# Optimization experiments

Measured on AMD Instinct MI355X. Metric: run time of the kernel, lower is better.

## Reference

```python
"""Hybrid decoder trunk: DEPTH layers of a Hymba-style parallel-head-group block.

Each layer is macaron-style:
  x += 0.5 * g0 * SwiGLU(adaRMSNorm0(x))
  x += g1 * W_out[ concat( DilatedAttn(h1), ShortGatedConv(h1) ) ],  h1 = adaRMSNorm1(x)
  x += 0.5 * g2 * SwiGLU(adaRMSNorm2(x))
where adaRMSNorm_i(x) = RMSNorm(x) * (1 + scale_i(c)) + shift_i(c) and (shift, scale, gate)
come from a per-layer linear map of silu(c).
One combined input projection feeds both mixers: q|k|v for the attention head group and
B|C|u for the short-conv channel group.
Dilated attention (LongNet mixture of dilations, causal, NoPE, QK-norm): every attention
head evaluates three branches (window, dilation) in {(128,1),(512,4),(2048,16)}; query t
attends to t, t-d, t-2d, ... down to t-window (keys gathered by stride via a residue-class
reshape, then a banded 128-block sliding window). Branch outputs are combined with weights
proportional to their softmax denominators.
Short conv: y = B * conv3(C * u), causal depthwise width-3 convolution over positions.

Inputs:  x (BATCH, SEQ, D_MODEL), c (BATCH, D_MODEL), stacked per-layer weights.
Output:  (BATCH, SEQ, D_MODEL).
"""
import jax, jax.numpy as jnp
from jax import lax

D_MODEL = 1024
BATCH = 4
SEQ = 8192
DEPTH = 2

ATTN_WIDTH = D_MODEL // 2
HEAD_DIM = 64
N_ATTN_HEADS = ATTN_WIDTH // HEAD_DIM
CONV_WIDTH = D_MODEL - ATTN_WIDTH
CONV_K = 3
DILATED_BRANCHES = ((128, 1), (512, 4), (2048, 16))
BLOCK = 128
D_FF = 2816
N_SUB = 3
N_MOD = 3
IN_COLS = 3 * ATTN_WIDTH + 3 * CONV_WIDTH
EPS = 1e-6
NEG = -1e30


def _rmsnorm(x, g):
    xf = x.astype(jnp.float32)
    y = xf * lax.rsqrt(jnp.mean(xf * xf, axis=-1, keepdims=True) + EPS)
    return (y * g.astype(jnp.float32)).astype(x.dtype)


def _band_attention(q, k, v, span):
    """Causal sliding window over a (strided) sequence: query i sees keys i-span..i.
    q, k, v: (N, L, H, hd), L a multiple of BLOCK, span <= BLOCK.
    Returns normalised output (N, L, H, hd) and log softmax denominator (N, L, H) in f32."""
    n, L, h, hd = q.shape
    nb = L // BLOCK
    qb = q.reshape(n, nb, BLOCK, h, hd)
    kb = k.reshape(n, nb, BLOCK, h, hd)
    vb = v.reshape(n, nb, BLOCK, h, hd)
    zk = jnp.zeros_like(kb[:, :1])
    k2 = jnp.concatenate([jnp.concatenate([zk, kb[:, :-1]], axis=1), kb], axis=2)
    v2 = jnp.concatenate([jnp.concatenate([zk, vb[:, :-1]], axis=1), vb], axis=2)
    s = jnp.einsum('nbqhd,nbkhd->nbhqk', qb, k2).astype(jnp.float32) * (hd ** -0.5)
    qi = jnp.arange(BLOCK)[:, None] + BLOCK
    kj = jnp.arange(2 * BLOCK)[None, :]
    dist = qi - kj
    band = (dist >= 0) & (dist <= span)
    blk = jnp.arange(nb)[:, None, None]
    mask = band[None] & ((blk > 0) | (kj[None] >= BLOCK))
    s = jnp.where(mask[None, :, None], s, NEG)
    m = jnp.max(s, axis=-1, keepdims=True)
    p = jnp.exp(s - m)
    l = jnp.sum(p, axis=-1, keepdims=True)
    o = jnp.einsum('nbhqk,nbkhd->nbqhd', (p / l).astype(v.dtype), v2)
    lse = (m + jnp.log(l))[..., 0]
    return o.reshape(n, L, h, hd), lse.transpose(0, 1, 3, 2).reshape(n, L, h)


def _dilated_branch(q, k, v, window, dilation):
    """Query t attends to t - j*dilation, j = 0..window/dilation. Keys gathered by stride:
    positions t = m*dilation + r are regrouped by residue r, giving a dense sliding window
    on each strided subsequence."""
    b, s, h, hd = q.shape
    L = s // dilation
    Lp = -(-L // BLOCK) * BLOCK

    def to_res(t):
        t = t.reshape(b, L, dilation, h, hd).transpose(0, 2, 1, 3, 4).reshape(b * dilation, L, h, hd)
        return jnp.pad(t, ((0, 0), (0, Lp - L), (0, 0), (0, 0)))

    o, lse = _band_attention(to_res(q), to_res(k), to_res(v), window // dilation)
    o = o[:, :L].reshape(b, dilation, L, h, hd).transpose(0, 2, 1, 3, 4).reshape(b, s, h, hd)
    lse = lse[:, :L].reshape(b, dilation, L, h).transpose(0, 2, 1, 3).reshape(b, s, h)
    return o, lse


def _dilated_attention(q, k, v):
    outs, lses = [], []
    for window, dilation in DILATED_BRANCHES:
        o, lse = _dilated_branch(q, k, v, window, dilation)
        outs.append(o)
        lses.append(lse)
    wts = jax.nn.softmax(jnp.stack(lses, axis=-1), axis=-1)
    return jnp.einsum('bshr,rbshd->bshd', wts.astype(q.dtype), jnp.stack(outs, axis=0))


def _short_conv(u, w, bias):
    """Causal depthwise conv, width CONV_K: y[t] = sum_k w[k] u[t-CONV_K+1+k]."""
    y = lax.conv_general_dilated(
        u, w[:, None, :].astype(u.dtype), window_strides=(1,),
        padding=((CONV_K - 1, 0),), dimension_numbers=('NWC', 'WIO', 'NWC'),
        feature_group_count=u.shape[-1])
    return y + bias


def _swiglu(h, w1, w2):
    g, up = jnp.split(h @ w1, 2, axis=-1)
    return (jax.nn.silu(g) * up) @ w2


def _mixer(h, w_in, q_g, k_g, conv_w, conv_b, w_out):
    b, s, _ = h.shape
    A, C = ATTN_WIDTH, CONV_WIDTH
    proj = h @ w_in
    q, k, v, gb, gc, u = jnp.split(proj, [A, 2 * A, 3 * A, 3 * A + C, 3 * A + 2 * C], axis=-1)
    q = _rmsnorm(q.reshape(b, s, N_ATTN_HEADS, HEAD_DIM), q_g)
    k = _rmsnorm(k.reshape(b, s, N_ATTN_HEADS, HEAD_DIM), k_g)
    v = v.reshape(b, s, N_ATTN_HEADS, HEAD_DIM)
    y_attn = _dilated_attention(q, k, v).reshape(b, s, A)
    y_conv = gb * _short_conv(gc * u, conv_w, conv_b)
    return jnp.concatenate([y_attn, y_conv], axis=-1) @ w_out


def setup_inputs(seed: int = 0) -> dict:
    key = jax.random.key(seed)
    ks = jax.random.split(key, 14)
    D = D_MODEL
    nrm = jax.random.normal
    return {
        "x": nrm(ks[0], (BATCH, SEQ, D), jnp.float32),
        "c": nrm(ks[1], (BATCH, D), jnp.float32),
        "w_ada": nrm(ks[2], (DEPTH, D, N_SUB * N_MOD * D), jnp.float32) * (0.5 * D ** -0.5),
        "b_ada": nrm(ks[3], (DEPTH, N_SUB * N_MOD * D), jnp.float32) * 0.02,
        "norm_g": 1.0 + 0.02 * nrm(ks[4], (DEPTH, N_SUB, D), jnp.float32),
        "w_in": nrm(ks[5], (DEPTH, D, IN_COLS), jnp.float32) * D ** -0.5,
        "q_norm_g": 1.0 + 0.02 * nrm(ks[6], (DEPTH, HEAD_DIM), jnp.float32),
        "k_norm_g": 1.0 + 0.02 * nrm(ks[7], (DEPTH, HEAD_DIM), jnp.float32),
        "conv_w": nrm(ks[8], (DEPTH, CONV_K, CONV_WIDTH), jnp.float32) * CONV_K ** -0.5,
        "conv_b": nrm(ks[9], (DEPTH, CONV_WIDTH), jnp.float32) * 0.02,
        "w_out": nrm(ks[10], (DEPTH, D, D), jnp.float32) * D ** -0.5,
        "ffn_w1": nrm(ks[11], (DEPTH, 2, D, 2 * D_FF), jnp.float32) * D ** -0.5,
        "ffn_w2": nrm(ks[12], (DEPTH, 2, D_FF, D), jnp.float32) * D_FF ** -0.5,
    }


def reference(x, c, w_ada, b_ada, norm_g, w_in, q_norm_g, k_norm_g, conv_w, conv_b,
              w_out, ffn_w1, ffn_w2):
    b = x.shape[0]
    for layer in range(DEPTH):
        mod = (jax.nn.silu(c) @ w_ada[layer] + b_ada[layer]).reshape(b, N_SUB, N_MOD, D_MODEL)
        shift = mod[:, :, 0, None, :]
        scale = mod[:, :, 1, None, :]
        gate = mod[:, :, 2, None, :]

        def ada(z, i):
            return _rmsnorm(z, norm_g[layer, i]) * (1.0 + scale[:, i]) + shift[:, i]

        x = x + 0.5 * gate[:, 0] * _swiglu(ada(x, 0), ffn_w1[layer, 0], ffn_w2[layer, 0])
        x = x + gate[:, 1] * _mixer(ada(x, 1), w_in[layer], q_norm_g[layer], k_norm_g[layer],
                                    conv_w[layer], conv_b[layer], w_out[layer])
        x = x + 0.5 * gate[:, 2] * _swiglu(ada(x, 2), ffn_w1[layer, 1], ffn_w2[layer, 1])
    return x
```

## Files before the change

kernel.hip:

```cpp
#include <hip/hip_runtime.h>
#include <hip/hip_cooperative_groups.h>
#include <cstdio>
#include <cstdint>
namespace cg = cooperative_groups;
namespace pg8 {
#define PG8_LAS __attribute__((address_space(3)))
typedef unsigned short bf16_t;
typedef short bf16x8 __attribute__((ext_vector_type(8)));
typedef float f32x4 __attribute__((ext_vector_type(4)));
typedef unsigned u32x4 __attribute__((ext_vector_type(4)));
constexpr int BM = 256, BK = 64, HALF = 128, HTB = HALF * BK * 2  , STAGE_BYTES = 8 * HTB, NXCD = 8, WGM = 8;

__host__ __device__ __forceinline__ int lds_byte(int r, int c) { const int st = (r >> 4) * 2 + (c >> 5), rr = r & 15, cc = c & 31, ob = rr * 64 + cc * 2; return st * 1024 + (ob ^ (((ob >> 9) & 1) << 5)); }
__host__ __device__ __forceinline__ void stage_rc(int b, int& R, int& C) { const int st = b / 1024, sb = b % 1024, swz = sb ^ (((sb >> 9) & 1) << 5); R = (st >> 1) * 16 + swz / 64; C = (st & 1) * 32 + (swz % 64) / 2; }
__host__ __device__ __forceinline__ int perm32(int rho) { const int n = rho >> 4, i = rho & 15; return 8 * (i >> 2) + 4 * n + (i & 3); }

struct Unit { int pm, pn; };
struct Gemm { const bf16_t* A; const bf16_t* Bt; int M, N, K; };

struct StaticOrder {
    int nM, nN, nwg, G, c;
    __host__ __device__ void init(int M, int N, int G_, int c_) { nM = M / BM; nN = N / BM; nwg = nM * nN; G = G_; c = c_; }
    __host__ __device__ bool next(int i, Unit& u) const {
        const long L = (long)i * G + c; if (L >= nwg) return false;
// ... 9 lines not shown
__device__ __forceinline__ unsigned cvt_pk_bf16(float lo, float hi) { typedef float f2 __attribute__((ext_vector_type(2))); typedef __bf16 b2 __attribute__((ext_vector_type(2)));
    f2 v = {lo, hi}; b2 b = __builtin_convertvector(v, b2); return __builtin_bit_cast(unsigned, b); }
__device__ __forceinline__ float silu_f(float g) { return g * __builtin_amdgcn_rcpf(1.0f + __builtin_amdgcn_exp2f(-1.4426950408889634f * g)); }

struct EpiSwiglu {
    static constexpr bool PERM = true, AFTER_DRAIN = false;
    bf16_t* O; int ldc;
    __device__ __forceinline__ void operator()(const f32x4 (&acc)[2][2][4][2], const Unit& u, int wr, int wc, int fr, int fq) const {
        const int row0 = u.pm * BM + wr * 64 + fr, col0 = u.pn * HALF + wc * 32 + 8 * fq;
#pragma unroll
        for (int ai = 0; ai < 2; ++ai)
#pragma unroll
            for (int m = 0; m < 4; ++m) {
                const f32x4 g0 = acc[ai][0][m][0], g1 = acc[ai][0][m][1], u0 = acc[ai][1][m][0], u1 = acc[ai][1][m][1];
                u32x4 w;
                w.x = cvt_pk_bf16(silu_f(g0[0]) * u0[0], silu_f(g0[1]) * u0[1]); w.y = cvt_pk_bf16(silu_f(g0[2]) * u0[2], silu_f(g0[3]) * u0[3]);
                w.z = cvt_pk_bf16(silu_f(g1[0]) * u1[0], silu_f(g1[1]) * u1[1]); w.w = cvt_pk_bf16(silu_f(g1[2]) * u1[2], silu_f(g1[3]) * u1[3]);
                *(u32x4*)(O + (size_t)(row0 + ai * HALF + m * 16) * ldc + col0) = w;
            }
    }
};
struct EpiWin {
    static constexpr bool PERM = true, AFTER_DRAIN = false;
    bf16_t* O; int ldc; const float* qg; const float* kg; float qscale;
    __device__ __forceinline__ void operator()(const f32x4 (&acc)[2][2][4][2], const Unit& u, int wr, int wc, int fr, int fq) const {
        const int row0 = u.pm * BM + wr * 64 + fr, col0 = u.pn * BM + wc * 64 + 8 * fq;
        const int kind = u.pn < 2 ? 1 : (u.pn < 4 ? 2 : 0);
        f32x4 gv[2][2];
#pragma unroll
        for (int bj = 0; bj < 2; ++bj)
#pragma unroll
            for (int n = 0; n < 2; ++n) gv[bj][n] = kind ? *(const f32x4*)((kind == 1 ? qg : kg) + 32 * bj + 8 * fq + 4 * n) : (f32x4){1.f, 1.f, 1.f, 1.f};
        const float ks = kind == 1 ? qscale : 1.0f;
#pragma unroll
        for (int ai = 0; ai < 2; ++ai)
#pragma unroll
            for (int m = 0; m < 4; ++m) {
                float rs = 1.0f;
                if (kind) {
                    float ss = 0.f;
#pragma unroll
                    for (int bj = 0; bj < 2; ++bj)
#pragma unroll
                        for (int n = 0; n < 2; ++n) { const f32x4 x = acc[ai][bj][m][n]; ss += (x[0] * x[0] + x[1] * x[1]) + (x[2] * x[2] + x[3] * x[3]); }
                    ss += __shfl_xor(ss, 16); ss += __shfl_xor(ss, 32);
                    rs = ks * __builtin_amdgcn_rsqf(ss * (1.0f / 64.0f) + 1e-6f);
                }
                bf16_t* rowp = O + (size_t)(row0 + ai * HALF + m * 16) * ldc + col0;
#pragma unroll
                for (int bj = 0; bj < 2; ++bj) {
                    const f32x4 v0 = acc[ai][bj][m][0] * (gv[bj][0] * rs), v1 = acc[ai][bj][m][1] * (gv[bj][1] * rs);
                    u32x4 w; w.x = cvt_pk_bf16(v0[0], v0[1]); w.y = cvt_pk_bf16(v0[2], v0[3]); w.z = cvt_pk_bf16(v1[0], v1[1]); w.w = cvt_pk_bf16(v1[2], v1[3]);
                    *(u32x4*)(rowp + 32 * bj) = w;
                }
            }
    }
};
struct EpiResid {
    static constexpr bool PERM = false, AFTER_DRAIN = false;
    const float* xin; float* out; const float* gate; int gate_bstride; int rows_per_batch_shift; float gs;
    __device__ __forceinline__ void operator()(const f32x4 (&acc)[2][2][4][2], const Unit& u, int wr, int wc, int fr, int fq) const {
        const int b = (u.pm * BM) >> rows_per_batch_shift;
        const float* gp = gate + (size_t)b * gate_bstride;
        const int row0 = u.pm * BM + wr * 64 + fr, col0 = u.pn * BM + wc * 32 + 4 * fq;
        f32x4 gv[2][2];
#pragma unroll
        for (int bj = 0; bj < 2; ++bj)
#pragma unroll
            for (int n = 0; n < 2; ++n) gv[bj][n] = *(const f32x4*)(gp + col0 + bj * HALF + n * 16) * gs;
#pragma unroll
        for (int ai = 0; ai < 2; ++ai)
// ... 128 lines not shown
#define LAS __attribute__((address_space(3)))
typedef unsigned short bf16_t;
typedef short bf16x8 __attribute__((ext_vector_type(8)));
typedef short s16x4 __attribute__((ext_vector_type(4)));
typedef float f32x4 __attribute__((ext_vector_type(4)));
typedef float f32x16 __attribute__((ext_vector_type(16)));
typedef unsigned u32x4 __attribute__((ext_vector_type(4)));
typedef unsigned u32x2 __attribute__((ext_vector_type(2)));
constexpr int DM = 1024, NB = 4, SEQ = 8192, DEPTH = 2, FF = 2816, NH = 8, HD = 64, AW = 512, INC = 3072, MODW = 9216;
constexpr int M = NB * SEQ;
constexpr float EPS = 1e-6f;
constexpr float QSCALE = 0.125f * 1.4426950408889634f;
constexpr float NEGBIG = -1e30f;
constexpr int NWAVES = 8, NTHR = 512;
constexpr size_t MiB = 1u << 20;
constexpr size_t WS_MOD = 0;
constexpr size_t WS_W = 2 * MiB;
constexpr size_t W1_BYTES = (size_t)2 * FF * DM * 2, W2_BYTES = (size_t)DM * FF * 2, WIN_BYTES = (size_t)INC * DM * 2, WOUT_BYTES = (size_t)DM * DM * 2;
constexpr size_t LW_W1 = 0, LW_W2 = 2 * W1_BYTES, LW_WIN = LW_W2 + 2 * W2_BYTES, LW_WOUT = LW_WIN + WIN_BYTES, LW_BYTES = LW_WOUT + WOUT_BYTES;
static_assert(WS_W + DEPTH * LW_BYTES <= 88 * MiB, "weights");
constexpr size_t WS_H = 88 * MiB;
constexpr size_t WS_YC = 152 * MiB;
constexpr size_t WS_ACT = 216 * MiB;
constexpr size_t WS_O23 = 408 * MiB;
constexpr size_t WS_LSE = 472 * MiB;
constexpr size_t WS_CTL = 474 * MiB, CTL_BYTES = 16384;
constexpr size_t WS_END = 475 * MiB;
constexpr int RING_BYTES = 131072, WSCR_OFF = RING_BYTES, MISC_OFF = RING_BYTES + NWAVES * 512, LDS_BYTES = MISC_OFF + 256;

__device__ __forceinline__ float bf_lo(unsigned u) { return __uint_as_float(u << 16); }
__device__ __forceinline__ float bf_hi(unsigned u) { return __uint_as_float(u & 0xffff0000u); }
__device__ __forceinline__ float wave_sum(float v) {
#pragma unroll
    for (int o = 1; o < 64; o <<= 1) v += __shfl_xor(v, o);
    return v;
}
using pg8::cvt_pk_bf16;

__device__ __forceinline__ void transpose_item(const float* W, int K, int N, bf16_t* WT, int k0, int src_n0, int dst_n0, LAS float* scr, int lane) {
#pragma unroll 8
    for (int i = 0; i < 32; ++i) { const int kk = 2 * i + (lane >> 5); scr[kk * 33 + (lane & 31)] = W[(size_t)(k0 + kk) * N + src_n0 + (lane & 31)]; }
    asm volatile("s_waitcnt lgkmcnt(0)" ::: "memory");
    const int c = lane & 7;
#pragma unroll
    for (int j = 0; j < 4; ++j) { const int n = (lane >> 3) + 8 * j; const LAS float* s = scr + (8 * c) * 33 + n;
        u32x4 o; o.x = cvt_pk_bf16(s[0 * 33], s[1 * 33]); o.y = cvt_pk_bf16(s[2 * 33], s[3 * 33]); o.z = cvt_pk_bf16(s[4 * 33], s[5 * 33]); o.w = cvt_pk_bf16(s[6 * 33], s[7 * 33]);
// ... 49 lines not shown
    for (int chunk = gw; chunk < M / 16; chunk += NGW) {
        const int row0 = chunk * 16, b = row0 >> 13;
        const float* mp = modp + (size_t)b * MODW;
        f32x4 G[4], S[4];
#pragma unroll
        for (int j = 0; j < 4; ++j) { const int c = 4 * lane + 256 * j; G[j] = *(const f32x4*)(g + c) * (*(const f32x4*)(mp + DM + c) + 1.0f); S[j] = *(const f32x4*)(mp + c); }
        for (int r = 0; r < 16; ++r) {
            const f32x4* xr = (const f32x4*)(xin + (size_t)(row0 + r) * DM) + lane;
            f32x4 v[4]; float s = 0.f;
#pragma unroll
            for (int j = 0; j < 4; ++j) { v[j] = xr[64 * j]; s += (v[j].x * v[j].x + v[j].y * v[j].y) + (v[j].z * v[j].z + v[j].w * v[j].w); }
            const float rstd = 1.0f / sqrtf(wave_sum(s) * (1.0f / DM) + EPS);
            u32x2* o8 = (u32x2*)(h + (size_t)(row0 + r) * DM) + lane;
#pragma unroll
            for (int j = 0; j < 4; ++j) { const f32x4 o = v[j] * rstd * G[j] + S[j]; u32x2 w; w.x = cvt_pk_bf16(o.x, o.y); w.y = cvt_pk_bf16(o.z, o.w); o8[64 * j] = w; }
        }
    }
}

__device__ __forceinline__ int crow(int i, int hi) { return (i & 3) + 8 * (i >> 2) + 4 * hi; }
typedef short v4i16_t __attribute__((ext_vector_type(4)));
__device__ __forceinline__ s16x4 vtr(LAS const unsigned char* p) { return __builtin_bit_cast(s16x4, __builtin_amdgcn_ds_read_tr16_b64_v4i16((LAS v4i16_t*)p)); }

template <bool FINAL>
__device__ __forceinline__ void attn_item(LAS unsigned char* lds, const bf16_t* proj, int dil, int b, int h, int r, int nb, int br,
                                          bf16_t* o23, float* lse23, bf16_t* ycat, int tid, int lane, int wid) {
    const int half = wid >> 2, w = wid & 3, th = tid & 255, r32 = lane & 31, hi = lane >> 5;
    LAS unsigned char* Kl = lds + half * 65536; LAS unsigned char* Vl = Kl + 32768;
    LAS float* wsf = (LAS float*)(lds + WSCR_OFF + wid * 512);
    const size_t rowbase = (size_t)b * SEQ;
    {
        u32x4 kv[8], vv[8];
#pragma unroll
        for (int c = 0; c < 8; ++c) { const int idx = th + 256 * c, j = idx >> 3, ch = idx & 7; const int sidx = (nb - 1) * 128 + j;
            if (sidx >= 0) { const bf16_t* p = proj + (rowbase + (size_t)sidx * dil + r) * INC + h * HD + ch * 8; kv[c] = *(const u32x4*)(p + AW); vv[c] = *(const u32x4*)(p + 2 * AW); }
            else { kv[c] = (u32x4){0u, 0u, 0u, 0u}; vv[c] = (u32x4){0u, 0u, 0u, 0u}; } }
#pragma unroll
        for (int c = 0; c < 8; ++c) { const int idx = th + 256 * c, j = idx >> 3, ch = idx & 7;
            *(LAS u32x4*)(Kl + j * 128 + ((ch ^ ((j >> 1) & 7)) * 16)) = kv[c];
            *(LAS u32x4*)(Vl + j * 128 + (((ch >> 2) ^ ((j >> 1) & 1)) * 64) + (ch & 3) * 16) = vv[c]; }
    }
    const int qs = nb * 128 + 32 * w + r32;
    const size_t qrow = rowbase + (size_t)qs * dil + r;
    bf16x8 qf[4];
#pragma unroll
    for (int ks = 0; ks < 4; ++ks) qf[ks] = *(const bf16x8*)(proj + qrow * INC + h * HD + 16 * ks + 8 * hi);
    __syncthreads();
    f32x16 s[5];
#pragma unroll
    for (int tt = 0; tt < 5; ++tt) {
        const int kvrow = 32 * (w + tt) + r32;
        f32x16 a = {0.f, 0.f, 0.f, 0.f, 0.f, 0.f, 0.f, 0.f, 0.f, 0.f, 0.f, 0.f, 0.f, 0.f, 0.f, 0.f};
#pragma unroll
        for (int ks = 0; ks < 4; ++ks) { const bf16x8 kf = *(LAS const bf16x8*)(Kl + kvrow * 128 + (((2 * ks + hi) ^ ((kvrow >> 1) & 7)) * 16)); a = __builtin_amdgcn_mfma_f32_32x32x16_bf16(kf, qf[ks], a, 0, 0, 0); }
        s[tt] = a;
    }
#pragma unroll
    for (int i = 0; i < 16; ++i) { const int cr = crow(i, hi); if (cr < r32) s[0][i] = NEGBIG; if (cr > r32) s[4][i] = NEGBIG; }
    if (nb == 0) {
#pragma unroll
        for (int tt = 0; tt < 4; ++tt) if (w + tt < 4) {
#pragma unroll
            for (int i = 0; i < 16; ++i) s[tt][i] = NEGBIG; }
    }
    float mx = NEGBIG;
#pragma unroll
    for (int tt = 0; tt < 5; ++tt)
#pragma unroll
        for (int i = 0; i < 16; ++i) mx = fmaxf(mx, s[tt][i]);
    mx = fmaxf(mx, __shfl_xor(mx, 32));
    float l = 0.f;
#pragma unroll
    for (int tt = 0; tt < 5; ++tt)
#pragma unroll
        for (int i = 0; i < 16; ++i) { const float p = __builtin_amdgcn_exp2f(s[tt][i] - mx); s[tt][i] = p; l += p; }
    l += __shfl_xor(l, 32);
    f32x16 o[2];
#pragma unroll
    for (int d = 0; d < 2; ++d) o[d] = (f32x16){0.f, 0.f, 0.f, 0.f, 0.f, 0.f, 0.f, 0.f, 0.f, 0.f, 0.f, 0.f, 0.f, 0.f, 0.f, 0.f};
    const int i16 = lane & 15, q4 = i16 >> 2, p4 = i16 & 3, blk = (lane >> 4) & 1;
#pragma unroll
    for (int tt = 0; tt < 5; ++tt)
#pragma unroll
        for (int s2 = 0; s2 < 2; ++s2) {
            u32x4 pw; pw.x = cvt_pk_bf16(s[tt][8 * s2 + 0], s[tt][8 * s2 + 1]); pw.y = cvt_pk_bf16(s[tt][8 * s2 + 2], s[tt][8 * s2 + 3]);
            pw.z = cvt_pk_bf16(s[tt][8 * s2 + 4], s[tt][8 * s2 + 5]); pw.w = cvt_pk_bf16(s[tt][8 * s2 + 6], s[tt][8 * s2 + 7]);
            const bf16x8 pf = __builtin_bit_cast(bf16x8, pw);
            const int kvr = 32 * (w + tt) + 16 * s2 + 4 * hi + q4;
#pragma unroll
            for (int d = 0; d < 2; ++d) {
                LAS const unsigned char* vp = Vl + kvr * 128 + ((d ^ ((q4 >> 1) & 1)) * 64) + 32 * blk + 8 * p4;
                const s16x4 lo = vtr(vp), hi4 = vtr(vp + 8 * 128);
                const bf16x8 vf = (bf16x8){lo[0], lo[1], lo[2], lo[3], hi4[0], hi4[1], hi4[2], hi4[3]};
                o[d] = __builtin_amdgcn_mfma_f32_32x32x16_bf16(pf, vf, o[d], 0, 0, 0);
            }
        }
    const float lse = mx + __builtin_amdgcn_logf(l);
    if (!FINAL) {
        if (hi == 0) { wsf[r32] = 1.0f / l; lse23[((size_t)br * M + qrow) * NH + h] = lse; }
        bf16_t* ob = o23 + (size_t)br * M * AW;
#pragma unroll
        for (int i = 0; i < 16; ++i) { const int ql = crow(i, hi); const float c1 = wsf[ql];
            const size_t orow = rowbase + (size_t)(nb * 128 + 32 * w + ql) * dil + r;
#pragma unroll
            for (int d = 0; d < 2; ++d) ob[orow * AW + h * HD + 32 * d + r32] = (bf16_t)(cvt_pk_bf16(o[d][i] * c1, 0.f) & 0xffffu); }
    } else {
        const float l2 = lse23[(qrow) * NH + h], l3 = lse23[((size_t)M + qrow) * NH + h];
        const float mm = fmaxf(lse, fmaxf(l2, l3));
        const float e1 = __builtin_amdgcn_exp2f(lse - mm), e2 = __builtin_amdgcn_exp2f(l2 - mm), e3 = __builtin_amdgcn_exp2f(l3 - mm);
        const float inv = 1.0f / (e1 + e2 + e3);
        if (hi == 0) { wsf[r32] = e1 * inv / l; wsf[32 + r32] = e2 * inv; wsf[64 + r32] = e3 * inv; }
        const bf16_t* o2 = o23; const bf16_t* o3 = o23 + (size_t)M * AW;
#pragma unroll
        for (int i = 0; i < 16; ++i) { const int ql = crow(i, hi); const float c1 = wsf[ql], c2 = wsf[32 + ql], c3 = wsf[64 + ql];
            const size_t orow = rowbase + (size_t)(nb * 128 + 32 * w + ql);
#pragma unroll
            for (int d = 0; d < 2; ++d) { const size_t oi = orow * AW + h * HD + 32 * d + r32;
                const float v = c1 * o[d][i] + c2 * bf_lo((unsigned)o2[oi]) + c3 * bf_lo((unsigned)o3[oi]);
                ycat[orow * DM + h * HD + 32 * d + r32] = (bf16_t)(cvt_pk_bf16(v, 0.f) & 0xffffu); } }
    }
    __syncthreads();
}

__device__ __forceinline__ void attn_phase_a(LAS unsigned char* lds, const bf16_t* proj, bf16_t* o23, float* lse23, int tid, int lane, int wid) {
    for (int R = blockIdx.x; R < 2048; R += gridDim.x) {
        const int it = 2 * R + (wid >> 2);
        const int br = it >> 11, rem = it & 2047, bh = rem >> 6, rn = rem & 63;
        const int dil = br ? 16 : 4, nbc = 64 / dil, r = rn / nbc, nb = rn % nbc;
        attn_item<false>(lds, proj, dil, bh >> 3, bh & 7, r, nb, br, o23, lse23, nullptr, tid, lane, wid);
    }
}
__device__ __forceinline__ void attn_phase_b(LAS unsigned char* lds, const bf16_t* proj, bf16_t* o23, float* lse23, bf16_t* ycat, int tid, int lane, int wid) {
    for (int R = blockIdx.x; R < 1024; R += gridDim.x) {
        const int it = 2 * R + (wid >> 2);
        const int bh = it >> 6, nb = it & 63;
        attn_item<true>(lds, proj, 1, bh >> 3, bh & 7, 0, nb, 0, o23, lse23, ycat, tid, lane, wid);
    }
}
__device__ __forceinline__ void conv_phase(const bf16_t* proj, bf16_t* ycat, const float* cw, const float* cb, int tid) {
    for (int idx = blockIdx.x * NTHR + tid; idx < M * 64; idx += gridDim.x * NTHR) {
        const int row = idx >> 6, c0 = (idx & 63) * 8, t = row & (SEQ - 1);
        const bf16_t* p = proj + (size_t)row * INC + c0;
        const u32x4 gb = *(const u32x4*)(p + 1536), gc0 = *(const u32x4*)(p + 2048), u0 = *(const u32x4*)(p + 2560);
        u32x4 gc1 = {0u, 0u, 0u, 0u}, u1 = gc1, gc2 = gc1, u2 = gc1;
        if (t >= 1) { gc1 = *(const u32x4*)(p - INC + 2048); u1 = *(const u32x4*)(p - INC + 2560); }
        if (t >= 2) { gc2 = *(const u32x4*)(p - 2 * INC + 2048); u2 = *(const u32x4*)(p - 2 * INC + 2560); }
        u32x4 o;
#pragma unroll
        for (int e = 0; e < 4; ++e) {
            const int c = c0 + 2 * e;
            const float w0a = cw[c], w0b = cw[c + 1], w1a = cw[AW + c], w1b = cw[AW + c + 1], w2a = cw[2 * AW + c], w2b = cw[2 * AW + c + 1];
            const float ya = bf_lo(gb[e]) * (w2a * bf_lo(gc0[e]) * bf_lo(u0[e]) + w1a * bf_lo(gc1[e]) * bf_lo(u1[e]) + w0a * bf_lo(gc2[e]) * bf_lo(u2[e]) + cb[c]);
            const float yb = bf_hi(gb[e]) * (w2b * bf_hi(gc0[e]) * bf_hi(u0[e]) + w1b * bf_hi(gc1[e]) * bf_hi(u1[e]) + w0b * bf_hi(gc2[e]) * bf_hi(u2[e]) + cb[c + 1]);
            o[e] = cvt_pk_bf16(ya, yb);
        }
        *(u32x4*)(ycat + (size_t)row * DM + AW + c0) = o;
    }
}

#define XB_TMO      128
#define XB_XCNT(j)  (256  + 64 * (j))
#define XB_XSUB(j)  (1280 + 64 * (j))
#define XB_XGEN(j)  (2304 + 64 * (j))
#define XB_TOP      3328
#define XB_TOPGEN   3392
#define XCD_BAR_WORDS 3456
#define XB_SPIN_CAP (1u << 18)

__device__ __forceinline__ unsigned xb_ld(unsigned* p)              { return __hip_atomic_load(p, __ATOMIC_RELAXED, __HIP_MEMORY_SCOPE_AGENT); }
__device__ __forceinline__ unsigned xb_add(unsigned* p, unsigned v) { return __hip_atomic_fetch_add(p, v, __ATOMIC_RELAXED, __HIP_MEMORY_SCOPE_AGENT); }
__device__ __forceinline__ unsigned xb_xcc_id() { return (unsigned)__builtin_amdgcn_s_getreg((3 << 11) | 20) & 0xFu; }
#define XB_SPIN(cond, bar) do { unsigned _sp = 0; while (cond) { __builtin_amdgcn_s_sleep(1); \
    if ((++_sp & 255u) == 0u) { if (xb_ld(&(bar)[XB_TMO])) break; if (_sp > XB_SPIN_CAP) { atomicAdd(&(bar)[XB_TMO], 1u); break; } } } } while (0)

struct XcdBarrier {
    unsigned* bar; unsigned x;
    volatile LAS unsigned* st;
};

__device__ __forceinline__ XcdBarrier xcd_barrier_post(unsigned* bar, volatile LAS unsigned* st) {
    XcdBarrier b; b.bar = bar; b.x = xb_xcc_id(); b.st = st;
// ... 27 lines not shown
        if (old + 1u == (gen + 1u) * nloc) {
            __builtin_amdgcn_fence(__ATOMIC_RELEASE, "agent");
            asm volatile("s_waitcnt vmcnt(0)" ::: "memory");
            const unsigned og = xb_add(&bar[XB_TOP], 1u);
            const unsigned tg = og / nx;
            if (og + 1u == (tg + 1u) * nx) xb_add(&bar[XB_TOPGEN], 1u);
            else XB_SPIN(xb_ld(&bar[XB_TOPGEN]) == tg, bar);
            __builtin_amdgcn_fence(__ATOMIC_ACQUIRE, "agent");
            xb_add(&bar[XB_XGEN(b.x)], 1u);
            asm volatile("s_waitcnt vmcnt(0)" ::: "memory");
        } else {
            XB_SPIN(xb_ld(&bar[XB_XGEN(b.x)]) == gen, bar);
            __builtin_amdgcn_fence(__ATOMIC_ACQUIRE, "agent");
            asm volatile("s_waitcnt vmcnt(0)" ::: "memory");
        }
    }
    __syncthreads();
}

#ifndef MK_MULTI
#define MK_MULTI 0
#endif
constexpr int N_PHASES = 1 + 11 * DEPTH;
struct Args { In in; float* out; unsigned char* ws; int ph_lo, ph_hi; };
static_assert(sizeof(Args) == 15 * 8 + 8, "Args has no padding");

__global__ void __launch_bounds__(NTHR, 2) fwd_megakernel(Args a) {
    extern __shared__ __attribute__((aligned(16))) unsigned char lds_raw[];
    LAS unsigned char* lds = (LAS unsigned char*)lds_raw;
    cg::grid_group grid = cg::this_grid();
    unsigned char* ws = a.ws;
    volatile LAS unsigned* MISC = (volatile LAS unsigned*)(lds + MISC_OFF);
    if (threadIdx.x < 16) MISC[threadIdx.x] = 0u;
    __syncthreads();
    XcdBarrier bar; bar.bar = (unsigned*)(ws + WS_CTL); bar.x = 0; bar.st = nullptr;
    if (a.ph_hi - a.ph_lo > 1) bar = xcd_barrier_post((unsigned*)(ws + WS_CTL), MISC + 8);
    float* mod = (float*)(ws + WS_MOD);
    bf16_t* Hb = (bf16_t*)(ws + WS_H); bf16_t* YC = (bf16_t*)(ws + WS_YC); bf16_t* ACT = (bf16_t*)(ws + WS_ACT);
    bf16_t* O23 = (bf16_t*)(ws + WS_O23); float* LSE = (float*)(ws + WS_LSE);
    for (int ph_ = a.ph_lo; ph_ < a.ph_hi; ++ph_) {
        int ph = ph_; asm volatile("" : "+s"(ph));
        int tid = threadIdx.x; asm volatile("" : "+v"(tid));
        const int lane = tid & 63, wave = __builtin_amdgcn_readfirstlane(tid >> 6);
        if (ph == 0) { prologue(a.in, ws, lds, tid, lane, wave); }
        else {
            const int q = ph - 1, L = q / 11, k = q % 11;
            unsigned char* lw = ws + WS_W + (size_t)L * LW_BYTES;
            const float* lmod = mod + (size_t)L * NB * MODW;
            const float* xcur = (L == 0 && k <= 2) ? a.in.x : a.out;
            if (k == 0 || k == 3 || k == 8) {
                const int sub = k == 0 ? 0 : (k == 3 ? 1 : 2);
                norm_phase(xcur, Hb, a.in.norm_g + (size_t)(L * 3 + sub) * DM, lmod + sub * 3 * DM, lane, wave);
            } else if (k == 1 || k == 9) {
                const int f = k == 9;
                pg8::Gemm g{Hb, (const bf16_t*)(lw + LW_W1 + f * W1_BYTES), M, 2 * FF, DM}; pg8::StaticOrder S; S.init(M, 2 * FF, gridDim.x, blockIdx.x);
                pg8::EpiSwiglu E{ACT, FF};
                pg8::gemm_phase<pg8::EpiSwiglu, pg8::StaticOrder, true, true>(lds, tid, g, S, E);
            } else if (k == 2 || k == 10 || k == 7) {
                const int f = k == 10, sub = k == 2 ? 0 : (k == 7 ? 1 : 2);
                const bf16_t* A = k == 7 ? YC : ACT; const bf16_t* Bt = k == 7 ? (const bf16_t*)(lw + LW_WOUT) : (const bf16_t*)(lw + LW_W2 + f * W2_BYTES);
                pg8::Gemm g{A, Bt, M, DM, k == 7 ? DM : FF}; pg8::StaticOrder S; S.init(M, DM, gridDim.x, blockIdx.x);
                pg8::EpiResid E{xcur, a.out, lmod + sub * 3 * DM + 2 * DM, MODW, 13, k == 7 ? 1.0f : 0.5f};
                pg8::gemm_phase<pg8::EpiResid, pg8::StaticOrder, true, true>(lds, tid, g, S, E);
            } else if (k == 4) {
                pg8::Gemm g{Hb, (const bf16_t*)(lw + LW_WIN), M, INC, DM}; pg8::StaticOrder S; S.init(M, INC, gridDim.x, blockIdx.x);
                pg8::EpiWin E{ACT, INC, a.in.q_g + L * HD, a.in.k_g + L * HD, QSCALE};
                pg8::gemm_phase<pg8::EpiWin, pg8::StaticOrder, true, true>(lds, tid, g, S, E);
            } else if (k == 5) {
                attn_phase_a(lds, ACT, O23, LSE, tid, lane, wave);
            } else {
                attn_phase_b(lds, ACT, O23, LSE, YC, tid, lane, wave);
                conv_phase(ACT, YC, a.in.conv_w + (size_t)L * 3 * AW, a.in.conv_b + (size_t)L * AW, tid);
            }
        }
        if (ph_ + 1 < a.ph_hi) { if (ph_ == 0) grid.sync(); else xcd_barrier(bar); }
    }
}

extern "C" void kernel_launch(void* const* d_in, const int* in_sizes, int n_in, void* d_out, int out_size, void* d_ws, size_t ws_size, hipStream_t stream) {
    static int grid_blocks = 0;
    if (grid_blocks == 0) {
        if (n_in != 13 || in_sizes[0] != M * DM || out_size != M * DM || ws_size < WS_END) { fprintf(stderr, "kernel_launch: unexpected shapes (n_in %d, in0 %d, out %d, ws %zu)\n", n_in, n_in > 0 ? in_sizes[0] : -1, out_size, ws_size); grid_blocks = -1; return; }
        int dev = 0, cus = 0, per_cu = 0;
        hipGetDevice(&dev);
        hipDeviceGetAttribute(&cus, hipDeviceAttributeMultiprocessorCount, dev);
        if (hipFuncSetAttribute((const void*)fwd_megakernel, hipFuncAttributeMaxDynamicSharedMemorySize, LDS_BYTES) != hipSuccess) fprintf(stderr, "kernel_launch: hipFuncSetAttribute failed\n");
        if (hipOccupancyMaxActiveBlocksPerMultiprocessor(&per_cu, (const void*)fwd_megakernel, NTHR, LDS_BYTES) != hipSuccess || per_cu < 1) { fprintf(stderr, "kernel_launch: occupancy query says %d\n", per_cu); per_cu = 1; }
        (void)hipGetLastError();
        grid_blocks = cus * per_cu;
    }
    if (grid_blocks < 0) return;
    Args a{};
    const float** ip = (const float**)&a.in;
    for (int i = 0; i < 13; ++i) ip[i] = (const float*)d_in[i];
    a.out = (float*)d_out; a.ws = (unsigned char*)d_ws;
    if (hipMemsetAsync((char*)d_ws + WS_CTL, 0, CTL_BYTES, stream) != hipSuccess) { fprintf(stderr, "kernel_launch: memset failed\n"); return; }
#if MK_MULTI
// ... 9 lines not shown
```

Before: 3.428 ms.

## Store Q/K/V head-major, prefetch next attention item, online softmax per tile

The input-projection epilogue now writes q/k/v into a head-major (branch,batch,head,seq,64) buffer and packs conv channels into a narrower 1536-wide buffer. Attention loads become contiguous per head, and the next work item's K/V and Q are loaded into registers while the current one computes. Attention switches to an online-softmax loop over the five key tiles, with a transposed PV MFMA that gives vectorized output stores. The conv phase reuses products of the previous rows in a 16-row sliding loop. A PROBE_DUP_MASK hook and an extra per-phase __syncthreads are also added.

```diff
diff --git a/kernel.hip b/kernel.hip
--- a/kernel.hip
+++ b/kernel.hip
@@ -55,7 +55,7 @@
 };
 struct EpiWin {
     static constexpr bool PERM = true, AFTER_DRAIN = false;
-    bf16_t* O; int ldc; const float* qg; const float* kg; float qscale;
+    bf16_t* O; int ldc; bf16_t* QKV; const float* qg; const float* kg; float qscale;
     __device__ __forceinline__ void operator()(const f32x4 (&acc)[2][2][4][2], const Unit& u, int wr, int wc, int fr, int fq) const {
         const int row0 = u.pm * BM + wr * 64 + fr, col0 = u.pn * BM + wc * 64 + 8 * fq;
         const int kind = u.pn < 2 ? 1 : (u.pn < 4 ? 2 : 0);
@@ -79,7 +79,9 @@
                     ss += __shfl_xor(ss, 16); ss += __shfl_xor(ss, 32);
                     rs = ks * __builtin_amdgcn_rsqf(ss * (1.0f / 64.0f) + 1e-6f);
                 }
-                bf16_t* rowp = O + (size_t)(row0 + ai * HALF + m * 16) * ldc + col0;
+                const int row = row0 + ai * HALF + m * 16;
+                bf16_t* rowp = u.pn < 6 ? QKV + ((size_t)(((u.pn >> 1) * 4 + (row >> 13)) * 8 + (u.pn & 1) * 4 + wc) * 8192 + (row & 8191)) * 64 + 8 * fq
+                                        : O + (size_t)row * ldc + (col0 - 1536);
 #pragma unroll
                 for (int bj = 0; bj < 2; ++bj) {
                     const f32x4 v0 = acc[ai][bj][m][0] * (gv[bj][0] * rs), v1 = acc[ai][bj][m][1] * (gv[bj][1] * rs);
@@ -254,6 +256,7 @@
 constexpr size_t WS_H = 88 * MiB;
 constexpr size_t WS_YC = 152 * MiB;
 constexpr size_t WS_ACT = 216 * MiB;
+constexpr size_t WS_QKV = WS_ACT + 96 * MiB;
 constexpr size_t WS_O23 = 408 * MiB;
 constexpr size_t WS_LSE = 472 * MiB;
 constexpr size_t WS_CTL = 474 * MiB, CTL_BYTES = 16384;
@@ -349,69 +352,74 @@
 typedef short v4i16_t __attribute__((ext_vector_type(4)));
 __device__ __forceinline__ s16x4 vtr(LAS const unsigned char* p) { return __builtin_bit_cast(s16x4, __builtin_amdgcn_ds_read_tr16_b64_v4i16((LAS v4i16_t*)p)); }
 
+struct AttnItem { int dil, b, h, r, nb, br; };
+template <bool FINAL> __device__ __forceinline__ AttnItem attn_decode(int R, int wid) {
+    AttnItem t; const int it = 2 * R + (wid >> 2);
+    if (!FINAL) { const int br = it >> 11, rem = it & 2047, bh = rem >> 6, rn = rem & 63; t.br = br; t.dil = br ? 16 : 4; const int nbc = 64 / t.dil; t.r = rn / nbc; t.nb = rn % nbc; t.b = bh >> 3; t.h = bh & 7; }
+    else { const int bh = it >> 6; t.br = 0; t.dil = 1; t.r = 0; t.nb = it & 63; t.b = bh >> 3; t.h = bh & 7; }
+    return t;
+}
+__device__ __forceinline__ void attn_load(const bf16_t* proj, const AttnItem& t, u32x4 (&kv)[8], u32x4 (&vv)[8], int tid) {
+    const int th = tid & 255;
+    const bf16_t* kb = proj + (size_t)((NB + t.b) * NH + t.h) * SEQ * HD;
+#pragma unroll
+    for (int c = 0; c < 8; ++c) { const int idx = th + 256 * c, j = idx >> 3, ch = idx & 7; const int sidx = (t.nb - 1) * 128 + j;
+        if (sidx >= 0) { const bf16_t* p = kb + ((size_t)sidx * t.dil + t.r) * HD + ch * 8; kv[c] = *(const u32x4*)p; vv[c] = *(const u32x4*)(p + (size_t)NB * NH * SEQ * HD); }
+        else { kv[c] = (u32x4){0u, 0u, 0u, 0u}; vv[c] = (u32x4){0u, 0u, 0u, 0u}; } }
+}
+__device__ __forceinline__ void attn_load_q(const bf16_t* proj, const AttnItem& t, bf16x8 (&qf)[4], int lane, int wid) {
+    const int w = wid & 3, r32 = lane & 31, hi = lane >> 5;
+    const size_t qrow = (size_t)(t.b * NH + t.h) * SEQ + (size_t)(t.nb * 128 + 32 * w + r32) * t.dil + t.r;
+#pragma unroll
+    for (int ks = 0; ks < 4; ++ks) qf[ks] = *(const bf16x8*)(proj + qrow * HD + 16 * ks + 8 * hi);
+}
+__device__ __forceinline__ void attn_stage(LAS unsigned char* lds, const u32x4 (&kv)[8], const u32x4 (&vv)[8], int tid, int wid) {
+    const int th = tid & 255; LAS unsigned char* Kl = lds + (wid >> 2) * 65536; LAS unsigned char* Vl = Kl + 32768;
+#pragma unroll
+    for (int c = 0; c < 8; ++c) { const int idx = th + 256 * c, j = idx >> 3, ch = idx & 7;
+        *(LAS u32x4*)(Kl + j * 128 + ((ch ^ ((j >> 1) & 7)) * 16)) = kv[c];
+        *(LAS u32x4*)(Vl + j * 128 + (((ch >> 2) ^ ((j >> 1) & 1)) * 64) + (ch & 3) * 16) = vv[c]; }
+}
 template <bool FINAL>
-__device__ __forceinline__ void attn_item(LAS unsigned char* lds, const bf16_t* proj, int dil, int b, int h, int r, int nb, int br,
-                                          bf16_t* o23, float* lse23, bf16_t* ycat, int tid, int lane, int wid) {
-    const int half = wid >> 2, w = wid & 3, th = tid & 255, r32 = lane & 31, hi = lane >> 5;
-    LAS unsigned char* Kl = lds + half * 65536; LAS unsigned char* Vl = Kl + 32768;
-    LAS float* wsf = (LAS float*)(lds + WSCR_OFF + wid * 512);
-    const size_t rowbase = (size_t)b * SEQ;
-    {
-        u32x4 kv[8], vv[8];
-#pragma unroll
-        for (int c = 0; c < 8; ++c) { const int idx = th + 256 * c, j = idx >> 3, ch = idx & 7; const int sidx = (nb - 1) * 128 + j;
-            if (sidx >= 0) { const bf16_t* p = proj + (rowbase + (size_t)sidx * dil + r) * INC + h * HD + ch * 8; kv[c] = *(const u32x4*)(p + AW); vv[c] = *(const u32x4*)(p + 2 * AW); }
-            else { kv[c] = (u32x4){0u, 0u, 0u, 0u}; vv[c] = (u32x4){0u, 0u, 0u, 0u}; } }
-#pragma unroll
-        for (int c = 0; c < 8; ++c) { const int idx = th + 256 * c, j = idx >> 3, ch = idx & 7;
-            *(LAS u32x4*)(Kl + j * 128 + ((ch ^ ((j >> 1) & 7)) * 16)) = kv[c];
-            *(LAS u32x4*)(Vl + j * 128 + (((ch >> 2) ^ ((j >> 1) & 1)) * 64) + (ch & 3) * 16) = vv[c]; }
-    }
-    const int qs = nb * 128 + 32 * w + r32;
-    const size_t qrow = rowbase + (size_t)qs * dil + r;
-    bf16x8 qf[4];
-#pragma unroll
-    for (int ks = 0; ks < 4; ++ks) qf[ks] = *(const bf16x8*)(proj + qrow * INC + h * HD + 16 * ks + 8 * hi);
-    __syncthreads();
-    f32x16 s[5];
-#pragma unroll
-    for (int tt = 0; tt < 5; ++tt) {
-        const int kvrow = 32 * (w + tt) + r32;
-        f32x16 a = {0.f, 0.f, 0.f, 0.f, 0.f, 0.f, 0.f, 0.f, 0.f, 0.f, 0.f, 0.f, 0.f, 0.f, 0.f, 0.f};
-#pragma unroll
-        for (int ks = 0; ks < 4; ++ks) { const bf16x8 kf = *(LAS const bf16x8*)(Kl + kvrow * 128 + (((2 * ks + hi) ^ ((kvrow >> 1) & 7)) * 16)); a = __builtin_amdgcn_mfma_f32_32x32x16_bf16(kf, qf[ks], a, 0, 0, 0); }
-        s[tt] = a;
-    }
-#pragma unroll
-    for (int i = 0; i < 16; ++i) { const int cr = crow(i, hi); if (cr < r32) s[0][i] = NEGBIG; if (cr > r32) s[4][i] = NEGBIG; }
-    if (nb == 0) {
-#pragma unroll
-        for (int tt = 0; tt < 4; ++tt) if (w + tt < 4) {
-#pragma unroll
-            for (int i = 0; i < 16; ++i) s[tt][i] = NEGBIG; }
-    }
-    float mx = NEGBIG;
-#pragma unroll
-    for (int tt = 0; tt < 5; ++tt)
-#pragma unroll
-        for (int i = 0; i < 16; ++i) mx = fmaxf(mx, s[tt][i]);
-    mx = fmaxf(mx, __shfl_xor(mx, 32));
-    float l = 0.f;
-#pragma unroll
-    for (int tt = 0; tt < 5; ++tt)
-#pragma unroll
-        for (int i = 0; i < 16; ++i) { const float p = __builtin_amdgcn_exp2f(s[tt][i] - mx); s[tt][i] = p; l += p; }
-    l += __shfl_xor(l, 32);
+__device__ __forceinline__ void attn_compute(LAS unsigned char* lds, const bf16_t* proj, const AttnItem& t, const AttnItem& nxt, bool more, bf16x8 (&qf)[4], bf16_t* o23, float* lse23, bf16_t* ycat, int lane, int wid) {
+    const int w = wid & 3, r32 = lane & 31, hi = lane >> 5;
+    LAS unsigned char* Kl = lds + (wid >> 2) * 65536; LAS unsigned char* Vl = Kl + 32768;
+    const int nb = t.nb;
     f32x16 o[2];
 #pragma unroll
     for (int d = 0; d < 2; ++d) o[d] = (f32x16){0.f, 0.f, 0.f, 0.f, 0.f, 0.f, 0.f, 0.f, 0.f, 0.f, 0.f, 0.f, 0.f, 0.f, 0.f, 0.f};
     const int i16 = lane & 15, q4 = i16 >> 2, p4 = i16 & 3, blk = (lane >> 4) & 1;
-#pragma unroll
-    for (int tt = 0; tt < 5; ++tt)
+    float mx = NEGBIG, l = 0.f;
+#pragma unroll
+    for (int tt = 4; tt >= 0; --tt) {
+        if (nb == 0 && w + tt < 4) continue;
+        const int kvrow = 32 * (w + tt) + r32;
+        f32x16 sc = {0.f, 0.f, 0.f, 0.f, 0.f, 0.f, 0.f, 0.f, 0.f, 0.f, 0.f, 0.f, 0.f, 0.f, 0.f, 0.f};
+#pragma unroll
+        for (int ks = 0; ks < 4; ++ks) { const bf16x8 kf = *(LAS const bf16x8*)(Kl + kvrow * 128 + (((2 * ks + hi) ^ ((kvrow >> 1) & 7)) * 16)); sc = __builtin_amdgcn_mfma_f32_32x32x16_bf16(kf, qf[ks], sc, 0, 0, 0); }
+        if (tt == 4) {
+#pragma unroll
+            for (int i = 0; i < 16; ++i) if (crow(i, hi) > r32) sc[i] = NEGBIG; }
+        if (tt == 0) {
+#pragma unroll
+            for (int i = 0; i < 16; ++i) if (crow(i, hi) < r32) sc[i] = NEGBIG; }
+        float tm = sc[0];
+#pragma unroll
+        for (int i = 1; i < 16; ++i) tm = fmaxf(tm, sc[i]);
+        tm = fmaxf(tm, __shfl_xor(tm, 32));
+        const float mn = fmaxf(mx, tm);
+        if (tt != 4) { const float f = __builtin_amdgcn_exp2f(mx - mn); l *= f;
+#pragma unroll
+            for (int d = 0; d < 2; ++d)
+#pragma unroll
+                for (int i = 0; i < 16; ++i) o[d][i] *= f; }
+        mx = mn;
+#pragma unroll
+        for (int i = 0; i < 16; ++i) { const float p = __builtin_amdgcn_exp2f(sc[i] - mx); sc[i] = p; l += p; }
 #pragma unroll
         for (int s2 = 0; s2 < 2; ++s2) {
-            u32x4 pw; pw.x = cvt_pk_bf16(s[tt][8 * s2 + 0], s[tt][8 * s2 + 1]); pw.y = cvt_pk_bf16(s[tt][8 * s2 + 2], s[tt][8 * s2 + 3]);
-            pw.z = cvt_pk_bf16(s[tt][8 * s2 + 4], s[tt][8 * s2 + 5]); pw.w = cvt_pk_bf16(s[tt][8 * s2 + 6], s[tt][8 * s2 + 7]);
+            u32x4 pw; pw.x = cvt_pk_bf16(sc[8 * s2 + 0], sc[8 * s2 + 1]); pw.y = cvt_pk_bf16(sc[8 * s2 + 2], sc[8 * s2 + 3]);
+            pw.z = cvt_pk_bf16(sc[8 * s2 + 4], sc[8 * s2 + 5]); pw.w = cvt_pk_bf16(sc[8 * s2 + 6], sc[8 * s2 + 7]);
             const bf16x8 pf = __builtin_bit_cast(bf16x8, pw);
             const int kvr = 32 * (w + tt) + 16 * s2 + 4 * hi + q4;
 #pragma unroll
@@ -419,71 +427,95 @@
                 LAS const unsigned char* vp = Vl + kvr * 128 + ((d ^ ((q4 >> 1) & 1)) * 64) + 32 * blk + 8 * p4;
                 const s16x4 lo = vtr(vp), hi4 = vtr(vp + 8 * 128);
                 const bf16x8 vf = (bf16x8){lo[0], lo[1], lo[2], lo[3], hi4[0], hi4[1], hi4[2], hi4[3]};
-                o[d] = __builtin_amdgcn_mfma_f32_32x32x16_bf16(pf, vf, o[d], 0, 0, 0);
+                o[d] = __builtin_amdgcn_mfma_f32_32x32x16_bf16(vf, pf, o[d], 0, 0, 0);
             }
         }
+    }
+    l += __shfl_xor(l, 32);
+    if (more) attn_load_q(proj, nxt, qf, lane, wid);
     const float lse = mx + __builtin_amdgcn_logf(l);
+    const int tok = (nb * 128 + 32 * w + r32) * t.dil + t.r;
+    const size_t qrow = (size_t)t.b * SEQ + tok, hrow = (size_t)(t.b * NH + t.h) * SEQ + tok;
     if (!FINAL) {
-        if (hi == 0) { wsf[r32] = 1.0f / l; lse23[((size_t)br * M + qrow) * NH + h] = lse; }
-        bf16_t* ob = o23 + (size_t)br * M * AW;
-#pragma unroll
-        for (int i = 0; i < 16; ++i) { const int ql = crow(i, hi); const float c1 = wsf[ql];
-            const size_t orow = rowbase + (size_t)(nb * 128 + 32 * w + ql) * dil + r;
-#pragma unroll
-            for (int d = 0; d < 2; ++d) ob[orow * AW + h * HD + 32 * d + r32] = (bf16_t)(cvt_pk_bf16(o[d][i] * c1, 0.f) & 0xffffu); }
+        const float c1 = 1.0f / l;
+        if (hi == 0) lse23[(size_t)t.br * M * NH + hrow] = lse;
+        bf16_t* ob = o23 + ((size_t)t.br * M * NH + hrow) * HD + 4 * hi;
+#pragma unroll
+        for (int d = 0; d < 2; ++d)
+#pragma unroll
+            for (int g = 0; g < 4; ++g) { u32x2 wv; wv.x = cvt_pk_bf16(o[d][4 * g] * c1, o[d][4 * g + 1] * c1); wv.y = cvt_pk_bf16(o[d][4 * g + 2] * c1, o[d][4 * g + 3] * c1); *(u32x2*)(ob + 32 * d + 8 * g) = wv; }
     } else {
-        const float l2 = lse23[(qrow) * NH + h], l3 = lse23[((size_t)M + qrow) * NH + h];
+        const float l2 = lse23[hrow], l3 = lse23[(size_t)M * NH + hrow];
         const float mm = fmaxf(lse, fmaxf(l2, l3));
         const float e1 = __builtin_amdgcn_exp2f(lse - mm), e2 = __builtin_amdgcn_exp2f(l2 - mm), e3 = __builtin_amdgcn_exp2f(l3 - mm);
         const float inv = 1.0f / (e1 + e2 + e3);
-        if (hi == 0) { wsf[r32] = e1 * inv / l; wsf[32 + r32] = e2 * inv; wsf[64 + r32] = e3 * inv; }
-        const bf16_t* o2 = o23; const bf16_t* o3 = o23 + (size_t)M * AW;
-#pragma unroll
-        for (int i = 0; i < 16; ++i) { const int ql = crow(i, hi); const float c1 = wsf[ql], c2 = wsf[32 + ql], c3 = wsf[64 + ql];
-            const size_t orow = rowbase + (size_t)(nb * 128 + 32 * w + ql);
-#pragma unroll
-            for (int d = 0; d < 2; ++d) { const size_t oi = orow * AW + h * HD + 32 * d + r32;
-                const float v = c1 * o[d][i] + c2 * bf_lo((unsigned)o2[oi]) + c3 * bf_lo((unsigned)o3[oi]);
-                ycat[orow * DM + h * HD + 32 * d + r32] = (bf16_t)(cvt_pk_bf16(v, 0.f) & 0xffffu); } }
-    }
-    __syncthreads();
-}
-
-__device__ __forceinline__ void attn_phase_a(LAS unsigned char* lds, const bf16_t* proj, bf16_t* o23, float* lse23, int tid, int lane, int wid) {
-    for (int R = blockIdx.x; R < 2048; R += gridDim.x) {
-        const int it = 2 * R + (wid >> 2);
-        const int br = it >> 11, rem = it & 2047, bh = rem >> 6, rn = rem & 63;
-        const int dil = br ? 16 : 4, nbc = 64 / dil, r = rn / nbc, nb = rn % nbc;
-        attn_item<false>(lds, proj, dil, bh >> 3, bh & 7, r, nb, br, o23, lse23, nullptr, tid, lane, wid);
-    }
-}
-__device__ __forceinline__ void attn_phase_b(LAS unsigned char* lds, const bf16_t* proj, bf16_t* o23, float* lse23, bf16_t* ycat, int tid, int lane, int wid) {
-    for (int R = blockIdx.x; R < 1024; R += gridDim.x) {
-        const int it = 2 * R + (wid >> 2);
-        const int bh = it >> 6, nb = it & 63;
-        attn_item<true>(lds, proj, 1, bh >> 3, bh & 7, 0, nb, 0, o23, lse23, ycat, tid, lane, wid);
+        const float c1 = e1 * inv / l, c2 = e2 * inv, c3 = e3 * inv;
+        const bf16_t* o2 = o23 + hrow * HD + 4 * hi; const bf16_t* o3 = o2 + (size_t)M * AW;
+        bf16_t* yo = ycat + qrow * DM + t.h * HD + 4 * hi;
+#pragma unroll
+        for (int d = 0; d < 2; ++d)
+#pragma unroll
+            for (int g = 0; g < 4; ++g) { const u32x2 a2 = *(const u32x2*)(o2 + 32 * d + 8 * g), a3 = *(const u32x2*)(o3 + 32 * d + 8 * g);
+                u32x2 wv;
+                wv.x = cvt_pk_bf16(c1 * o[d][4 * g] + c2 * bf_lo(a2.x) + c3 * bf_lo(a3.x), c1 * o[d][4 * g + 1] + c2 * bf_hi(a2.x) + c3 * bf_hi(a3.x));
+                wv.y = cvt_pk_bf16(c1 * o[d][4 * g + 2] + c2 * bf_lo(a2.y) + c3 * bf_lo(a3.y), c1 * o[d][4 * g + 3] + c2 * bf_hi(a2.y) + c3 * bf_hi(a3.y));
+                *(u32x2*)(yo + 32 * d + 8 * g) = wv; }
+    }
+}
+template <bool FINAL>
+__device__ __forceinline__ void attn_phase(LAS unsigned char* lds, const bf16_t* proj, bf16_t* o23, float* lse23, bf16_t* ycat, int tid, int lane, int wid) {
+    constexpr int NR = FINAL ? 1024 : 2048;
+    int R = blockIdx.x; if (R >= NR) return;
+    u32x4 kv[8], vv[8]; bf16x8 qf[4];
+    AttnItem cur = attn_decode<FINAL>(R, wid);
+    attn_load(proj, cur, kv, vv, tid); attn_load_q(proj, cur, qf, lane, wid);
+    for (;;) {
+        attn_stage(lds, kv, vv, tid, wid);
+        __syncthreads();
+        const int Rn = R + gridDim.x; const bool more = Rn < NR;
+        AttnItem nxt = cur;
+        if (more) { nxt = attn_decode<FINAL>(Rn, wid); attn_load(proj, nxt, kv, vv, tid); }
+        attn_compute<FINAL>(lds, proj, cur, nxt, more, qf, o23, lse23, ycat, lane, wid);
+        __syncthreads();
+        if (!more) break;
+        cur = nxt; R = Rn;
     }
 }
 __device__ __forceinline__ void conv_phase(const bf16_t* proj, bf16_t* ycat, const float* cw, const float* cb, int tid) {
-    for (int idx = blockIdx.x * NTHR + tid; idx < M * 64; idx += gridDim.x * NTHR) {
-        const int row = idx >> 6, c0 = (idx & 63) * 8, t = row & (SEQ - 1);
-        const bf16_t* p = proj + (size_t)row * INC + c0;
-        const u32x4 gb = *(const u32x4*)(p + 1536), gc0 = *(const u32x4*)(p + 2048), u0 = *(const u32x4*)(p + 2560);
-        u32x4 gc1 = {0u, 0u, 0u, 0u}, u1 = gc1, gc2 = gc1, u2 = gc1;
-        if (t >= 1) { gc1 = *(const u32x4*)(p - INC + 2048); u1 = *(const u32x4*)(p - INC + 2560); }
-        if (t >= 2) { gc2 = *(const u32x4*)(p - 2 * INC + 2048); u2 = *(const u32x4*)(p - 2 * INC + 2560); }
-        u32x4 o;
-#pragma unroll
-        for (int e = 0; e < 4; ++e) {
-            const int c = c0 + 2 * e;
-            const float w0a = cw[c], w0b = cw[c + 1], w1a = cw[AW + c], w1b = cw[AW + c + 1], w2a = cw[2 * AW + c], w2b = cw[2 * AW + c + 1];
-            const float ya = bf_lo(gb[e]) * (w2a * bf_lo(gc0[e]) * bf_lo(u0[e]) + w1a * bf_lo(gc1[e]) * bf_lo(u1[e]) + w0a * bf_lo(gc2[e]) * bf_lo(u2[e]) + cb[c]);
-            const float yb = bf_hi(gb[e]) * (w2b * bf_hi(gc0[e]) * bf_hi(u0[e]) + w1b * bf_hi(gc1[e]) * bf_hi(u1[e]) + w0b * bf_hi(gc2[e]) * bf_hi(u2[e]) + cb[c + 1]);
-            o[e] = cvt_pk_bf16(ya, yb);
+    const int c0 = (tid & 63) * 8;
+    float w0[8], w1[8], w2[8], bb[8];
+#pragma unroll
+    for (int e = 0; e < 8; ++e) { w0[e] = cw[c0 + e]; w1[e] = cw[AW + c0 + e]; w2[e] = cw[2 * AW + c0 + e]; bb[e] = cb[c0 + e]; }
+    for (int chunk = (blockIdx.x * NTHR + tid) >> 6; chunk < M / 16; chunk += (gridDim.x * NTHR) >> 6) {
+        const int row0 = chunk * 16, t0 = row0 & (SEQ - 1);
+        float p1[8], p2[8];
+#pragma unroll
+        for (int e = 0; e < 8; ++e) { p1[e] = 0.f; p2[e] = 0.f; }
+        if (t0 >= 2) {
+            const bf16_t* p = proj + (size_t)(row0 - 2) * 1536 + c0;
+            const u32x4 ga = *(const u32x4*)(p + 512), ua = *(const u32x4*)(p + 1024), gb1 = *(const u32x4*)(p + 1536 + 512), ub1 = *(const u32x4*)(p + 1536 + 1024);
+#pragma unroll
+            for (int e = 0; e < 4; ++e) { p2[2 * e] = bf_lo(ga[e]) * bf_lo(ua[e]); p2[2 * e + 1] = bf_hi(ga[e]) * bf_hi(ua[e]); p1[2 * e] = bf_lo(gb1[e]) * bf_lo(ub1[e]); p1[2 * e + 1] = bf_hi(gb1[e]) * bf_hi(ub1[e]); }
         }
-        *(u32x4*)(ycat + (size_t)row * DM + AW + c0) = o;
-    }
-}
+#pragma unroll 4
+        for (int rr = 0; rr < 16; ++rr) {
+            const bf16_t* p = proj + (size_t)(row0 + rr) * 1536 + c0;
+            const u32x4 gb = *(const u32x4*)p, gc = *(const u32x4*)(p + 512), uu = *(const u32x4*)(p + 1024);
+            float p0[8], y[8];
+#pragma unroll
+            for (int e = 0; e < 4; ++e) { p0[2 * e] = bf_lo(gc[e]) * bf_lo(uu[e]); p0[2 * e + 1] = bf_hi(gc[e]) * bf_hi(uu[e]); }
+#pragma unroll
+            for (int e = 0; e < 8; ++e) y[e] = w2[e] * p0[e] + w1[e] * p1[e] + w0[e] * p2[e] + bb[e];
+            u32x4 o;
+#pragma unroll
+            for (int e = 0; e < 4; ++e) o[e] = cvt_pk_bf16(bf_lo(gb[e]) * y[2 * e], bf_hi(gb[e]) * y[2 * e + 1]);
+            *(u32x4*)(ycat + (size_t)(row0 + rr) * DM + AW + c0) = o;
+#pragma unroll
+            for (int e = 0; e < 8; ++e) { p2[e] = p1[e]; p1[e] = p0[e]; }
+        }
+    }
+}
+
 
 #define XB_TMO      128
 #define XB_XCNT(j)  (256  + 64 * (j))
@@ -557,6 +589,9 @@
 #define MK_MULTI 0
 #endif
 constexpr int N_PHASES = 1 + 11 * DEPTH;
+#ifndef PROBE_DUP_MASK
+#define PROBE_DUP_MASK 0
+#endif
 struct Args { In in; float* out; unsigned char* ws; int ph_lo, ph_hi; };
 static_assert(sizeof(Args) == 15 * 8 + 8, "Args has no padding");
 
@@ -564,6 +599,7 @@
     extern __shared__ __attribute__((aligned(16))) unsigned char lds_raw[];
     LAS unsigned char* lds = (LAS unsigned char*)lds_raw;
     cg::grid_group grid = cg::this_grid();
+    const int wave0 = __builtin_amdgcn_readfirstlane(threadIdx.x >> 6);
     unsigned char* ws = a.ws;
     volatile LAS unsigned* MISC = (volatile LAS unsigned*)(lds + MISC_OFF);
     if (threadIdx.x < 16) MISC[threadIdx.x] = 0u;
@@ -572,11 +608,16 @@
     if (a.ph_hi - a.ph_lo > 1) bar = xcd_barrier_post((unsigned*)(ws + WS_CTL), MISC + 8);
     float* mod = (float*)(ws + WS_MOD);
     bf16_t* Hb = (bf16_t*)(ws + WS_H); bf16_t* YC = (bf16_t*)(ws + WS_YC); bf16_t* ACT = (bf16_t*)(ws + WS_ACT);
+    bf16_t* QKVb = (bf16_t*)(ws + WS_QKV);
     bf16_t* O23 = (bf16_t*)(ws + WS_O23); float* LSE = (float*)(ws + WS_LSE);
     for (int ph_ = a.ph_lo; ph_ < a.ph_hi; ++ph_) {
         int ph = ph_; asm volatile("" : "+s"(ph));
-        int tid = threadIdx.x; asm volatile("" : "+v"(tid));
-        const int lane = tid & 63, wave = __builtin_amdgcn_readfirstlane(tid >> 6);
+        int nrep = ((PROBE_DUP_MASK >> (ph == 0 ? 11 : (ph - 1) % 11)) & 1) + 1; asm volatile("" : "+s"(nrep));
+        for (int rep = 0; rep < nrep; ++rep) {
+        asm volatile("" : "+s"(ph));
+        int wave = wave0; asm volatile("" : "+s"(wave));
+        int lane = (int)__builtin_amdgcn_mbcnt_hi(~0u, __builtin_amdgcn_mbcnt_lo(~0u, 0u)); asm volatile("" : "+v"(lane));
+        const int tid = wave * 64 + lane;
         if (ph == 0) { prologue(a.in, ws, lds, tid, lane, wave); }
         else {
             const int q = ph - 1, L = q / 11, k = q % 11;
@@ -599,15 +640,16 @@
                 pg8::gemm_phase<pg8::EpiResid, pg8::StaticOrder, true, true>(lds, tid, g, S, E);
             } else if (k == 4) {
                 pg8::Gemm g{Hb, (const bf16_t*)(lw + LW_WIN), M, INC, DM}; pg8::StaticOrder S; S.init(M, INC, gridDim.x, blockIdx.x);
-                pg8::EpiWin E{ACT, INC, a.in.q_g + L * HD, a.in.k_g + L * HD, QSCALE};
+                pg8::EpiWin E{ACT, 1536, QKVb, a.in.q_g + L * HD, a.in.k_g + L * HD, QSCALE};
                 pg8::gemm_phase<pg8::EpiWin, pg8::StaticOrder, true, true>(lds, tid, g, S, E);
             } else if (k == 5) {
-                attn_phase_a(lds, ACT, O23, LSE, tid, lane, wave);
+                attn_phase<false>(lds, QKVb, O23, LSE, nullptr, tid, lane, wave);
             } else {
-                attn_phase_b(lds, ACT, O23, LSE, YC, tid, lane, wave);
+                attn_phase<true>(lds, QKVb, O23, LSE, YC, tid, lane, wave);
                 conv_phase(ACT, YC, a.in.conv_w + (size_t)L * 3 * AW, a.in.conv_b + (size_t)L * AW, tid);
             }
         }
+        __syncthreads(); }
         if (ph_ + 1 < a.ph_hi) { if (ph_ == 0) grid.sync(); else xcd_barrier(bar); }
     }
 }
```

After: 3.342 ms. -2.5%, faster.
